# Kernel tuning notes

Hardware: AMD Instinct MI355X
Metric: run time of the kernel (lower is better)

The kernel has to match this reference:

```python
import math
import jax, jax.numpy as jnp
from jax import lax

D_MODEL = 1024
BATCH = 8
SEQ = 2048
DEPTH = 2

N_MIXERS = 2
BRANCH_WIDTH = 2 * D_MODEL
XQ_WIDTH = BRANCH_WIDTH // 4
PRIMARY_WIDTH = BRANCH_WIDTH - XQ_WIDTH
MEM_LEN = 256
X_HEADS = 4
X_HEAD_DIM = XQ_WIDTH // X_HEADS
S5_GROUP_CH = 16
S5_GROUPS = PRIMARY_WIDTH // S5_GROUP_CH
S5_STATE = 64
S5_STEP_MIN = 1e-3
S5_STEP_MAX = 1e-1
MLA_NOPE = 128
MLA_ROPE = 64
MLA_V = 128
MLA_HEADS = PRIMARY_WIDTH // MLA_V
MLA_Q_LORA = D_MODEL // 2
MLA_KV_LORA = D_MODEL // 4
ROPE_THETA = 10000.0
Q_BLOCK = 128
EPS = 1e-6
N_S5 = (DEPTH + 1) // 2
N_MLA = DEPTH // 2
S5_IN_WIDTH = PRIMARY_WIDTH + XQ_WIDTH + BRANCH_WIDTH
MLA_IN_WIDTH = MLA_Q_LORA + MLA_KV_LORA + MLA_ROPE + XQ_WIDTH + BRANCH_WIDTH


def rms_norm(x, g):
    xf = x.astype(jnp.float32)
    y = xf * lax.rsqrt(jnp.mean(xf * xf, axis=-1, keepdims=True) + EPS)
    return (y * g.astype(jnp.float32)).astype(x.dtype)


def rotary_tables(positions):
    half = MLA_ROPE // 2
    inv_freq = ROPE_THETA ** (-jnp.arange(half, dtype=jnp.float32) / half)
    ang = positions.astype(jnp.float32)[:, :, None, None] * inv_freq
    return jnp.cos(ang), jnp.sin(ang)


def rotary(x, cos, sin):
    x1, x2 = jnp.split(x.astype(jnp.float32), 2, axis=-1)
    return jnp.concatenate([x1 * cos - x2 * sin, x1 * sin + x2 * cos], axis=-1).astype(x.dtype)


def _ssm_combine(left, right):
    a_l, b_l = left
    a_r, b_r = right
    return a_l * a_r, a_r * b_l + b_r


def s5_mix(u, lam_re, lam_im, log_step, b_re, b_im, c_re, c_im, d):
    bsz, seq, _ = u.shape
    f32 = jnp.float32
    uf = u.astype(f32).reshape(bsz, seq, S5_GROUPS, S5_GROUP_CH)
    lam = lax.complex(lam_re.astype(f32), lam_im.astype(f32))
    step = jnp.exp(log_step.astype(f32))[:, None]
    a_bar = jnp.exp(lam * step)
    b_mat = lax.complex(b_re.astype(f32), b_im.astype(f32))
    c_mat = lax.complex(c_re.astype(f32), c_im.astype(f32))
    b_bar = ((a_bar - 1.0) / lam)[..., None] * b_mat
    bu = jnp.einsum('blgc,gpc->blgp', uf.astype(jnp.complex64), b_bar)
    a_seq = jnp.broadcast_to(a_bar, (1, seq) + a_bar.shape)
    _, state = lax.associative_scan(_ssm_combine, (a_seq, bu), axis=1)
    y = jnp.einsum('blgp,gcp->blgc', state, c_mat).real + d.astype(f32).reshape(S5_GROUPS, S5_GROUP_CH) * uf
    return y.reshape(bsz, seq, PRIMARY_WIDTH).astype(u.dtype)


def causal_block_attention(q, k, v, scale):
    bsz, seq, heads, dk = q.shape
    dv = v.shape[-1]
    n_blocks = seq // Q_BLOCK
    q_blocks = q.reshape(bsz, n_blocks, Q_BLOCK, heads, dk).transpose(1, 0, 2, 3, 4)
    k_pos = jnp.arange(seq)

    def one_block(args):
        q_blk, blk = args
        s = jnp.einsum('bqhd,bkhd->bhqk', q_blk, k).astype(jnp.float32) * scale
        q_pos = blk * Q_BLOCK + jnp.arange(Q_BLOCK)
        s = jnp.where(k_pos[None, :] <= q_pos[:, None], s, jnp.finfo(jnp.float32).min)
        p = jax.nn.softmax(s, axis=-1).astype(v.dtype)
        return jnp.einsum('bhqk,bkhd->bqhd', p, v)

    out = lax.map(one_block, (q_blocks, jnp.arange(n_blocks)))
    return out.transpose(1, 0, 2, 3, 4).reshape(bsz, seq, heads, dv)


def memory_attention(xq, mem, mem_norm, w_mem_kv, xq_norm, xk_norm):
    bsz, seq, _ = xq.shape
    kv = rms_norm(mem, mem_norm) @ w_mem_kv
    k, v = jnp.split(kv, 2, axis=-1)
    k = rms_norm(k.reshape(bsz, -1, X_HEADS, X_HEAD_DIM), xk_norm)
    v = v.reshape(bsz, -1, X_HEADS, X_HEAD_DIM)
    q = rms_norm(xq.reshape(bsz, seq, X_HEADS, X_HEAD_DIM), xq_norm)
    s = jnp.einsum('blhd,bmhd->bhlm', q, k).astype(jnp.float32) * (X_HEAD_DIM ** -0.5)
    p = jax.nn.softmax(s, axis=-1).astype(v.dtype)
    return jnp.einsum('bhlm,bmhd->blhd', p, v).reshape(bsz, seq, XQ_WIDTH)


def merge_branches(x, mixer_out, xq, gate, mem, w_out, mem_norm, w_mem_kv, xq_norm, xk_norm):
    mem_out = memory_attention(xq, mem, mem_norm, w_mem_kv, xq_norm, xk_norm)
    o = jnp.concatenate([mixer_out, mem_out], axis=-1) * jax.nn.silu(gate)
    return x + o @ w_out


def s5_layer(x, mem, ln, w_in, lam_re, lam_im, log_step, b_re, b_im, c_re, c_im, d, w_glu,
             w_out, mem_norm, w_mem_kv, xq_norm, xk_norm):
    proj = rms_norm(x, ln) @ w_in
    u, xq, gate = jnp.split(proj, [PRIMARY_WIDTH, PRIMARY_WIDTH + XQ_WIDTH], axis=-1)
    y = s5_mix(u, lam_re, lam_im, log_step, b_re, b_im, c_re, c_im, d)
    y_a, y_b = jnp.split(jax.nn.gelu(y) @ w_glu, 2, axis=-1)
    y = y_a * jax.nn.sigmoid(y_b)
    return merge_branches(x, y, xq, gate, mem, w_out, mem_norm, w_mem_kv, xq_norm, xk_norm)


def mla_layer(x, mem, cos, sin, ln, w_in, q_lora_norm, kv_lora_norm, w_uq, w_ukv,
              q_nope_norm, k_nope_norm, q_rope_norm, k_rope_norm,
              w_out, mem_norm, w_mem_kv, xq_norm, xk_norm):
    bsz, seq, _ = x.shape
    proj = rms_norm(x, ln) @ w_in
    o1 = MLA_Q_LORA
    o2 = o1 + MLA_KV_LORA
    o3 = o2 + MLA_ROPE
    o4 = o3 + XQ_WIDTH
    c_q, c_kv, k_rope, xq, gate = jnp.split(proj, [o1, o2, o3, o4], axis=-1)
    q = (rms_norm(c_q, q_lora_norm) @ w_uq).reshape(bsz, seq, MLA_HEADS, MLA_NOPE + MLA_ROPE)
    kv = (rms_norm(c_kv, kv_lora_norm) @ w_ukv).reshape(bsz, seq, MLA_HEADS, MLA_NOPE + MLA_V)
    q_nope, q_rope = q[..., :MLA_NOPE], q[..., MLA_NOPE:]
    k_nope, v = kv[..., :MLA_NOPE], kv[..., MLA_NOPE:]
    q_rope = rotary(rms_norm(q_rope, q_rope_norm), cos, sin)
    k_rope = rotary(rms_norm(k_rope.reshape(bsz, seq, 1, MLA_ROPE), k_rope_norm), cos, sin)
    q_full = jnp.concatenate([rms_norm(q_nope, q_nope_norm), q_rope], axis=-1)
    k_full = jnp.concatenate([rms_norm(k_nope, k_nope_norm),
                              jnp.broadcast_to(k_rope, (bsz, seq, MLA_HEADS, MLA_ROPE))], axis=-1)
    attn = causal_block_attention(q_full, k_full, v, (MLA_NOPE + MLA_ROPE) ** -0.5)
    attn = attn.reshape(bsz, seq, PRIMARY_WIDTH)
    return merge_branches(x, attn, xq, gate, mem, w_out, mem_norm, w_mem_kv, xq_norm, xk_norm)


def setup_inputs(seed: int = 0) -> dict:
    key = jax.random.key(seed)
    k = jax.random.split(key, 32)
    f32 = jnp.float32

    def w(kk, shape, fan_in):
        return jax.random.normal(kk, shape, f32) * (fan_in ** -0.5)

    def gain(kk, shape):
        return 1.0 + 0.02 * jax.random.normal(kk, shape, f32)

    x = jax.random.normal(k[0], (BATCH, SEQ, D_MODEL), f32)
    mem = jax.random.normal(k[1], (BATCH, MEM_LEN, D_MODEL), f32)
    offsets = jax.random.randint(k[2], (BATCH, 1), 0, 4096, dtype=jnp.int32)
    positions = offsets + jnp.arange(SEQ, dtype=jnp.int32)[None, :]

    lam_im_base = math.pi * jnp.arange(S5_STATE, dtype=f32)
    return {
        "x": x,
        "mem": mem,
        "positions": positions,
        "ln_gain": gain(k[3], (DEPTH, D_MODEL)),
        "w_out": w(k[4], (DEPTH, BRANCH_WIDTH, D_MODEL), BRANCH_WIDTH),
        "mem_norm": gain(k[5], (DEPTH, D_MODEL)),
        "w_mem_kv": w(k[6], (DEPTH, D_MODEL, 2 * XQ_WIDTH), D_MODEL),
        "xq_norm": gain(k[7], (DEPTH, X_HEAD_DIM)),
        "xk_norm": gain(k[8], (DEPTH, X_HEAD_DIM)),
        "s5_w_in": w(k[9], (N_S5, D_MODEL, S5_IN_WIDTH), D_MODEL),
        "s5_lambda_re": -0.5 + 0.01 * jax.random.normal(k[10], (N_S5, S5_GROUPS, S5_STATE), f32),
        "s5_lambda_im": lam_im_base + 0.01 * jax.random.normal(k[11], (N_S5, S5_GROUPS, S5_STATE), f32),
        "s5_log_step": jax.random.uniform(k[12], (N_S5, S5_GROUPS), f32,
                                          math.log(S5_STEP_MIN), math.log(S5_STEP_MAX)),
        "s5_b_re": w(k[13], (N_S5, S5_GROUPS, S5_STATE, S5_GROUP_CH), 2 * S5_GROUP_CH),
        "s5_b_im": w(k[14], (N_S5, S5_GROUPS, S5_STATE, S5_GROUP_CH), 2 * S5_GROUP_CH),
        "s5_c_re": w(k[15], (N_S5, S5_GROUPS, S5_GROUP_CH, S5_STATE), S5_STATE),
        "s5_c_im": w(k[16], (N_S5, S5_GROUPS, S5_GROUP_CH, S5_STATE), S5_STATE),
        "s5_d": jax.random.normal(k[17], (N_S5, PRIMARY_WIDTH), f32),
        "s5_w_glu": w(k[18], (N_S5, PRIMARY_WIDTH, 2 * PRIMARY_WIDTH), PRIMARY_WIDTH),
        "mla_w_in": w(k[19], (N_MLA, D_MODEL, MLA_IN_WIDTH), D_MODEL),
        "mla_q_lora_norm": gain(k[20], (N_MLA, MLA_Q_LORA)),
        "mla_kv_lora_norm": gain(k[21], (N_MLA, MLA_KV_LORA)),
        "mla_w_uq": w(k[22], (N_MLA, MLA_Q_LORA, MLA_HEADS * (MLA_NOPE + MLA_ROPE)), MLA_Q_LORA),
        "mla_w_ukv": w(k[23], (N_MLA, MLA_KV_LORA, MLA_HEADS * (MLA_NOPE + MLA_V)), MLA_KV_LORA),
        "mla_q_nope_norm": gain(k[24], (N_MLA, MLA_NOPE)),
        "mla_k_nope_norm": gain(k[25], (N_MLA, MLA_NOPE)),
        "mla_q_rope_norm": gain(k[26], (N_MLA, MLA_ROPE)),
        "mla_k_rope_norm": gain(k[27], (N_MLA, MLA_ROPE)),
    }


def reference(x, mem, positions, ln_gain, w_out, mem_norm, w_mem_kv, xq_norm, xk_norm,
              s5_w_in, s5_lambda_re, s5_lambda_im, s5_log_step, s5_b_re, s5_b_im, s5_c_re, s5_c_im,
              s5_d, s5_w_glu, mla_w_in, mla_q_lora_norm, mla_kv_lora_norm, mla_w_uq, mla_w_ukv,
              mla_q_nope_norm, mla_k_nope_norm, mla_q_rope_norm, mla_k_rope_norm):
    cos, sin = rotary_tables(positions)
    for i in range(DEPTH):
        j = i // N_MIXERS
        if i % N_MIXERS == 0:
            x = s5_layer(x, mem, ln_gain[i], s5_w_in[j], s5_lambda_re[j], s5_lambda_im[j], s5_log_step[j],
                         s5_b_re[j], s5_b_im[j], s5_c_re[j], s5_c_im[j], s5_d[j], s5_w_glu[j],
                         w_out[i], mem_norm[i], w_mem_kv[i], xq_norm[i], xk_norm[i])
        else:
            x = mla_layer(x, mem, cos, sin, ln_gain[i], mla_w_in[j], mla_q_lora_norm[j], mla_kv_lora_norm[j],
                          mla_w_uq[j], mla_w_ukv[j], mla_q_nope_norm[j], mla_k_nope_norm[j],
                          mla_q_rope_norm[j], mla_k_rope_norm[j],
                          w_out[i], mem_norm[i], w_mem_kv[i], xq_norm[i], xk_norm[i])
    return x
```

## Files before the change

### kernel.hip

```cpp
#include <hip/hip_runtime.h>
#include <hip/hip_fp16.h>
#include <hip/hip_cooperative_groups.h>
#include <cstdio>
namespace cg = cooperative_groups;

#ifndef PHMASK
#define PHMASK 0x7ff
#endif
#define PHEN(k) ((PHMASK >> (k)) & 1)
#ifndef DUPMASK
#define DUPMASK 0
#endif
#define NREP(k) (((DUPMASK >> (k)) & 1) ? 2 : 1)
#ifndef MULTI_LAUNCH
#define MULTI_LAUNCH 0
#endif

typedef _Float16 h16;
typedef h16 h16x8 __attribute__((ext_vector_type(8)));
typedef h16 h16x4 __attribute__((ext_vector_type(4)));
typedef float f32x16 __attribute__((ext_vector_type(16)));
typedef float f32x4 __attribute__((ext_vector_type(4)));
__device__ __forceinline__ float4 nt_load4(const float* p) { const f32x4 v = __builtin_nontemporal_load((const f32x4*)p); return make_float4(v[0], v[1], v[2], v[3]); }
#define MFMA16(a, b, c) __builtin_amdgcn_mfma_f32_16x16x32_f16((a), (b), (c), 0, 0, 0)
// ... 218 lines not shown
        for (int i = 0; i < 8; ++i) {
            const int r = 8 * (wave * 8 + i) + rl;
            const int c = (lane & 7) ^ ((4 * (i & 1) + (lane >> 4)) & 7);
            src[i] = (r < 128) ? A + (size_t)r * lda + c * 8 : B + (size_t)(r - 128) * ldb + c * 8;
        }
    }
    const int xs = (q >> 1) & 7;
    int fo[4];
#pragma unroll
    for (int kk = 0; kk < 4; ++kk) fo[kk] = q * 128 + (((kk * 2 + hf) ^ xs) << 4);
#define G_GLDS(stage_, k0_)                                                                                           \
    _Pragma("unroll") for (int i = 0; i < 8; ++i)                                                                     \
        __builtin_amdgcn_global_load_lds((const unsigned*)(src[i] + (k0_)), (unsigned*)(lds + (stage_) * 32768 + (wave * 8 + i) * 1024), 16, 0, 0);
#define G_FRAG(buf_, kk_, FA, FB)                                                                                     \
    FA = *(const h16x8*)(lds + (buf_) * 32768 + wave * (32 * 128) + fo[kk_]);                                         \
    _Pragma("unroll") for (int j = 0; j < 4; ++j)                                                                     \
        FB[j] = *(const h16x8*)(lds + (buf_) * 32768 + 16384 + j * (32 * 128) + fo[kk_]);
#define G_MMA(FA, FB) _Pragma("unroll") for (int j = 0; j < 4; ++j) acc[j] = SWAP ? MFMA32(FB[j], FA, acc[j]) : MFMA32(FA, FB[j], acc[j]);
#define G_STEP(buf_, kload_)                                                                                          \
    {                                                                                                                 \
        h16x8 fa0, fb0[4], fa1, fb1[4];                                                                               \
        asm volatile("s_waitcnt vmcnt(0)" ::: "memory");                                                              \
        __syncthreads();                                                                                              \
        G_GLDS((buf_) ^ 1, kload_);                                                                                   \
        G_FRAG(buf_, 0, fa0, fb0);                                                                                    \
        G_FRAG(buf_, 1, fa1, fb1);                                                                                    \
        __builtin_amdgcn_sched_barrier(0);                                                                            \
        G_MMA(fa0, fb0);                                                                                              \
        __builtin_amdgcn_sched_barrier(0);                                                                            \
        G_FRAG(buf_, 2, fa0, fb0);                                                                                    \
        __builtin_amdgcn_sched_barrier(0);                                                                            \
        G_MMA(fa1, fb1);                                                                                              \
        __builtin_amdgcn_sched_barrier(0);                                                                            \
        G_FRAG(buf_, 3, fa1, fb1);                                                                                    \
        __builtin_amdgcn_sched_barrier(0);                                                                            \
        G_MMA(fa0, fb0);                                                                                              \
        G_MMA(fa1, fb1);                                                                                              \
    }
    __syncthreads();
    G_GLDS(0, 0);
    const int klast = (nk - 1) << 6;
    for (int kt = 0; kt < nk; kt += 2) {
        { const int k0 = min((kt + 1) << 6, klast); G_STEP(0, k0); }
        { const int k1 = min((kt + 2) << 6, klast); G_STEP(1, k1); }
    }
    asm volatile("s_waitcnt vmcnt(0)" ::: "memory");
#undef G_GLDS
#undef G_FRAG
#undef G_MMA
#undef G_STEP
}

template <bool SWAP, bool AGM = false>
DI void gemm_tile256(const h16* __restrict__ A, int lda, const h16* __restrict__ B, int ldb, int K, char* lds, f32x16 (&acc)[2][4], int tid, bool prefetched = false) {
    const int lane = tid & 63, wave = __builtin_amdgcn_readfirstlane(tid >> 6), q = lane & 31, hf = lane >> 5;
#pragma unroll
    for (int hh = 0; hh < 2; ++hh)
#pragma unroll
        for (int j = 0; j < 4; ++j)
#pragma unroll
            for (int i = 0; i < 16; ++i) acc[hh][j][i] = 0.f;
    const int nk = K >> 5;
    const h16* src[6];
    {
        const int rl = lane >> 2, c = (lane & 3) ^ ((lane >> 4) & 3);
#pragma unroll
        for (int i = 0; i < 6; ++i) {
            const int r = 16 * (wave * 6 + i) + rl;
            if (AGM) src[i] = (r < 256) ? A + (size_t)(c >> 1) * TOK * 16 + (size_t)r * 16 + 8 * (c & 1) : B + (size_t)(r - 256) * ldb + c * 8;
            else src[i] = (r < 256) ? A + (size_t)r * lda + c * 8 : B + (size_t)(r - 256) * ldb + c * 8;
        }
    }
#define T_KOFF(i_, k0_) ((AGM && (16 * (wave * 6 + (i_)) < 256)) ? (size_t)(k0_) * TOK : (size_t)(k0_))
    const int xs = (q >> 2) & 3;
    const int fo0 = q * 64 + ((hf ^ xs) << 4), fo1 = q * 64 + (((2 + hf) ^ xs) << 4);
#define T_GLDS(stage_, k0_)                                                                                           \
    _Pragma("unroll") for (int i = 0; i < 6; ++i)                                                                     \
        __builtin_amdgcn_global_load_lds((const unsigned*)(src[i] + T_KOFF(i, k0_)), (unsigned*)(lds + (stage_) * 24576 + (wave * 6 + i) * 1024), 16, 0, 0);
#define T_STEP(buf_, kload_)                                                                                          \
    {                                                                                                                 \
        h16x8 fa[2][2], fb[2][4];                                                                                     \
        asm volatile("s_waitcnt vmcnt(0)" ::: "memory");                                                              \
        __syncthreads();                                                                                              \
        _Pragma("unroll") for (int hh = 0; hh < 2; ++hh) fa[0][hh] = *(const h16x8*)(lds + (buf_) * 24576 + (wave * 64 + hh * 32) * 64 + fo0); \
        _Pragma("unroll") for (int j = 0; j < 4; ++j) fb[0][j] = *(const h16x8*)(lds + (buf_) * 24576 + 16384 + (j * 32) * 64 + fo0); \
        __builtin_amdgcn_sched_barrier(0);                                                                            \
        T_GLDS((buf_) ^ 1, kload_);                                                                                   \
        _Pragma("unroll") for (int hh = 0; hh < 2; ++hh) fa[1][hh] = *(const h16x8*)(lds + (buf_) * 24576 + (wave * 64 + hh * 32) * 64 + fo1); \
        _Pragma("unroll") for (int j = 0; j < 4; ++j) fb[1][j] = *(const h16x8*)(lds + (buf_) * 24576 + 16384 + (j * 32) * 64 + fo1); \
        _Pragma("unroll") for (int kk = 0; kk < 2; ++kk)                                                              \
            _Pragma("unroll") for (int hh = 0; hh < 2; ++hh)                                                          \
                _Pragma("unroll") for (int j = 0; j < 4; ++j) acc[hh][j] = SWAP ? MFMA32(fb[kk][j], fa[kk][hh], acc[hh][j]) : MFMA32(fa[kk][hh], fb[kk][j], acc[hh][j]); \
    }
    if (!prefetched) {
        __syncthreads();
        T_GLDS(0, 0);
    }
    const int klast = (nk - 1) << 5;
    for (int kt = 0; kt < nk; kt += 2) {
        { const int k0 = min((kt + 1) << 5, klast); T_STEP(0, k0); }
        { const int k1 = min((kt + 2) << 5, klast); T_STEP(1, k1); }
    }
    asm volatile("s_waitcnt vmcnt(0)" ::: "memory");
#undef T_GLDS
#undef T_STEP
#undef T_KOFF
}
constexpr int STG256 = 38912;
template <bool AGM>
DI void gemm256_prefetch(const h16* __restrict__ A, int lda, const h16* __restrict__ B, int ldb, char* lds, int tid) {
    const int lane = tid & 63, wave = __builtin_amdgcn_readfirstlane(tid >> 6);
    const int rl = lane >> 2, c = (lane & 3) ^ ((lane >> 4) & 3);
#pragma unroll
    for (int i = 0; i < 6; ++i) {
        const int r = 16 * (wave * 6 + i) + rl;
        const h16* sp;
        if (AGM) sp = (r < 256) ? A + (size_t)(c >> 1) * TOK * 16 + (size_t)r * 16 + 8 * (c & 1) : B + (size_t)(r - 256) * ldb + c * 8;
        else sp = (r < 256) ? A + (size_t)r * lda + c * 8 : B + (size_t)(r - 256) * ldb + c * 8;
        __builtin_amdgcn_global_load_lds((const unsigned*)sp, (unsigned*)(lds + (wave * 6 + i) * 1024), 16, 0, 0);
    }
}
DI bool tile_map256(int bid, int nblk, int it, int NT, int& mt, int& nt) {
    const int x = bid & 7, li = bid >> 3, nper = nblk >> 3;
    const int n = li + it * nper;
    if (n >= 8 * NT) return false;
    mt = x * 8 + (n / (4 * NT)) * 4 + (n & 3);
    nt = (n >> 2) % NT;
    return true;
}

DI void row_scales(const h16* __restrict__ A, int K, int m0, char* lds, int tid) {
    __syncthreads();
    const int row = tid >> 1, half = tid & 1, n = K >> 1;
    const h16* ap = A + (size_t)(m0 + row) * K + half * n;
    float ss = 0.f;
    for (int c = 0; c < n; c += 8) {
        h16x8 v = *(const h16x8*)(ap + c);
#pragma unroll
        for (int e = 0; e < 8; ++e) { float f = (float)v[e]; ss += f * f; }
    }
    ss += __shfl_xor(ss, 1);
    if (half == 0) ((float*)(lds + LDS_RS))[row] = rsqrtf(ss / (float)K + EPS);
    __syncthreads();
}

DI void epi_store(const f32x16 (&acc)[4], h16* __restrict__ dst, int ld, int mrow0, int col0, int q, int hf) {
#pragma unroll
    for (int i = 0; i < 16; ++i) {
        h16* rp = dst + (size_t)(mrow0 + crow(i, hf)) * ld + col0 + q;
#pragma unroll
        for (int j = 0; j < 4; ++j) rp[32 * j] = (h16)acc[j][i];
    }
}
DI void epi_norm128(const f32x16 (&acc)[4], const float* __restrict__ gain, const float* rs, int rsrow0, h16* __restrict__ dst, size_t rowstride,
                    int q, int hf) {
    float g[4];
#pragma unroll
    for (int j = 0; j < 4; ++j) g[j] = gain[32 * j + q];
    const float* rsb = rs ? rs + rsrow0 + 4 * hf : nullptr;
    dst += (size_t)(4 * hf) * rowstride;
#pragma unroll
    for (int i = 0; i < 16; ++i) {
        const int r = (i & 3) + 8 * (i >> 2);
        const float pre = rsb ? rsb[r] : 1.f;
        float v[4]; float ss = 0.f;
#pragma unroll
        for (int j = 0; j < 4; ++j) { v[j] = acc[j][i] * pre; ss += v[j] * v[j]; }
        ss = half_sum(ss);
        const float sc = rsqrtf(ss * (1.f / 128.f) + EPS);
        h16* rp = dst + (size_t)r * rowstride + q;
#pragma unroll
        for (int j = 0; j < 4; ++j) rp[32 * j] = (h16)(v[j] * sc * g[j]);
    }
// ... 143 lines not shown
#pragma unroll
    for (int j = 0; j < 4; ++j)
#pragma unroll
        for (int g4 = 0; g4 < 4; ++g4) {
            h16x4 v;
            if (mode == 2) {
#pragma unroll
                for (int e = 0; e < 4; ++e) v[e] = (h16)siluf_(acc[j][4 * g4 + e] * pre);
            } else {
#pragma unroll
                for (int e = 0; e < 4; ++e) v[e] = (h16)(acc[j][4 * g4 + e] * sc);
            }
            *(h16x4*)(srow + 32 * j + 8 * g4) = v;
        }
    if (mode == 1) t_flush128g(stg, dst, ld, gain, lane);
    else if (ld == 0) t_flush_gm(stg, dst, lane);
    else t_flush128(stg, dst, ld, lane);
}
DI void t_rope64(const f32x16& a0, const f32x16& a1, const float* __restrict__ gain, float pre, float posf, h16* __restrict__ rowp, int hf) {
    float ss = 0.f;
#pragma unroll
    for (int i = 0; i < 16; ++i) { const float v0 = a0[i] * pre, v1 = a1[i] * pre; ss += v0 * v0 + v1 * v1; }
    ss += __shfl_xor(ss, 32);
    const float sc = rsqrtf(ss * (1.f / 64.f) + EPS) * pre;
#pragma unroll
    for (int g4 = 0; g4 < 4; ++g4) {
        h16x4 o1, o2;
#pragma unroll
        for (int e = 0; e < 4; ++e) {
            const int d = 8 * g4 + 4 * hf + e;
            const float invf = exp2f(-(float)d * 0.41524101186092029f);
            float sn, cs; fast_sincos(posf * invf, sn, cs);
            const float x1 = a0[4 * g4 + e] * sc * gain[d], x2 = a1[4 * g4 + e] * sc * gain[32 + d];
            o1[e] = (h16)(x1 * cs - x2 * sn); o2[e] = (h16)(x1 * sn + x2 * cs);
        }
        *(h16x4*)(rowp + 8 * g4 + 4 * hf) = o1;
        *(h16x4*)(rowp + 32 + 8 * g4 + 4 * hf) = o2;
    }
}

template <int DK, bool CAUSAL>
DI void attn_item(const h16* __restrict__ Qb, int qstride, const h16* __restrict__ Kn, int knstride, const h16* __restrict__ Kr,
                  const h16* __restrict__ Vt, int vtstride, int vtile, int nkt, int q0, h16* __restrict__ outb, int ostride, float sc,
                  char* lds, int tid) {
    constexpr int KSTR = (DK + 8) * 2;
    constexpr int CPK = DK / 8;
    constexpr int NKC = 64 * CPK / 256;
    constexpr int NKS = DK / 16;
    char* Ks = lds; char* Vs = lds + 64 * KSTR;
    const int lane = tid & 63, wave = __builtin_amdgcn_readfirstlane(tid >> 6), q = lane & 31, hf = lane >> 5;
    h16x8 qf[NKS];
#pragma unroll
    for (int ks = 0; ks < NKS; ++ks) qf[ks] = *(const h16x8*)(Qb + (size_t)(wave * 32 + q) * qstride + 16 * ks + 8 * hf);
    h16x8 kreg[NKC], vreg[4];
    f32x16 o[4];
#pragma unroll
    for (int j = 0; j < 4; ++j)
#pragma unroll
        for (int i = 0; i < 16; ++i) o[j][i] = 0.f;
    float m_run = -1e30f, l_run = 0.f;
    const int qw0 = q0 + wave * 32, qglob = qw0 + q;
    const int sq = swap23(q);

    const int tk_off = (tid >> 4) * knstride + (tid & 15) * 8;
    const int tr_off = (tid >> 3) * 64 + (tid & 7) * 8;
    const int tv_off = (tid >> 3) * vtstride + (tid & 7) * 8;
    const int lk_off = (tid >> 4) * KSTR + (tid & 15) * 16;
    const int lr_off = (tid >> 3) * KSTR + 256 + (tid & 7) * 16;
    const int lv_off = (tid >> 3) * 144 + (tid & 7) * 16;
#define ATT_LOAD(kt_)                                                                                                 \
    {                                                                                                                 \
        const h16* knp = Kn + (size_t)((kt_) * 64) * knstride;                                                        \
        _Pragma("unroll") for (int i = 0; i < 4; ++i) kreg[i] = *(const h16x8*)(knp + (16 * i) * knstride + tk_off);  \
        if (DK == 192) {                                                                                              \
            const h16* krp = Kr + (size_t)((kt_) * 64) * 64;                                                          \
            _Pragma("unroll") for (int i = 0; i < NKC - 4; ++i) kreg[4 + i] = *(const h16x8*)(krp + (32 * i) * 64 + tr_off); \
        }                                                                                                             \
        const h16* vp = Vt + (size_t)(kt_) * vtile;                                                                   \
        _Pragma("unroll") for (int i = 0; i < 4; ++i) vreg[i] = *(const h16x8*)(vp + (32 * i) * vtstride + tv_off);   \
    }
    ATT_LOAD(0);
    for (int kt = 0; kt < nkt; ++kt) {
        __syncthreads();
#pragma unroll
        for (int i = 0; i < 4; ++i) *(h16x8*)(Ks + lk_off + (16 * i) * KSTR) = kreg[i];
        if (DK == 192) {
#pragma unroll
            for (int i = 0; i < NKC - 4; ++i) *(h16x8*)(Ks + lr_off + (32 * i) * KSTR) = kreg[4 + i];
        }
#pragma unroll
        for (int i = 0; i < 4; ++i) *(h16x8*)(Vs + lv_off + (32 * i) * 144) = vreg[i];
        __syncthreads();
        if (kt + 1 < nkt) ATT_LOAD(kt + 1);
        const bool skip = CAUSAL && (64 * kt > qw0 + 31);
        if (!skip) {
            f32x16 s0, s1;
#pragma unroll
            for (int i = 0; i < 16; ++i) { s0[i] = 0.f; s1[i] = 0.f; }
#pragma unroll
            for (int ks = 0; ks < NKS; ++ks) {
                h16x8 k0 = *(const h16x8*)(Ks + sq * KSTR + (16 * ks + 8 * hf) * 2);
                h16x8 k1 = *(const h16x8*)(Ks + (32 + sq) * KSTR + (16 * ks + 8 * hf) * 2);
                s0 = MFMA32(k0, qf[ks], s0);
                s1 = MFMA32(k1, qf[ks], s1);
            }
            const bool needmask = CAUSAL && (64 * kt + 63 > qw0);
            float mx = -1e30f;
            if (needmask) {
#pragma unroll
                for (int i = 0; i < 16; ++i) {
                    const int key = kt * 64 + 16 * (i >> 3) + 8 * hf + (i & 7);
                    if (key > qglob) s0[i] = -1e30f;
                    if (key + 32 > qglob) s1[i] = -1e30f;
                }
            }
#pragma unroll
            for (int i = 0; i < 16; ++i) mx = fmaxf(mx, fmaxf(s0[i], s1[i]));
            mx = fmaxf(mx, __shfl_xor(mx, 32));
            const float mnew = fmaxf(m_run, mx);
            const float alpha = __builtin_amdgcn_exp2f((m_run - mnew) * sc);
            m_run = mnew;
            const float msc = mnew * sc;
            float rsum = 0.f;
#pragma unroll
            for (int i = 0; i < 16; ++i) {
                float p0 = __builtin_amdgcn_exp2f(fmaf(s0[i], sc, -msc)), p1 = __builtin_amdgcn_exp2f(fmaf(s1[i], sc, -msc));
                s0[i] = p0; s1[i] = p1; rsum += p0 + p1;
            }
            l_run = l_run * alpha + rsum;
            if (__builtin_amdgcn_ballot_w64(alpha != 1.f) != 0ull) {
#pragma unroll
                for (int j = 0; j < 4; ++j)
#pragma unroll
                    for (int i = 0; i < 16; ++i) o[j][i] *= alpha;
            }
#pragma unroll
            for (int t2 = 0; t2 < 4; ++t2) {
                h16x8 pf;
#pragma unroll
                for (int e = 0; e < 8; ++e) pf[e] = (h16)((t2 < 2) ? s0[8 * (t2 & 1) + e] : s1[8 * (t2 & 1) + e]);
#pragma unroll
                for (int j = 0; j < 4; ++j) {
                    h16x8 vf = *(const h16x8*)(Vs + (32 * j + q) * 144 + (16 * t2 + 8 * hf) * 2);
                    o[j] = MFMA32(vf, pf, o[j]);
                }
            }
        }
    }
#undef ATT_LOAD
    const float l = l_run + __shfl_xor(l_run, 32);
    const float inv = 1.f / l;
    __syncthreads();
    {
        char* stg = lds + wave * 8704;
        t_store(o, (h16*)(stg + q * 272), hf, inv);
        t_flush128_mul(stg, outb + (size_t)(wave * 32) * ostride, ostride, lane);
    }
}

DI void mem_attn_phase(const P& p, int layer, int* ctr, char* lds, int tid) {
    const h16* xq = (const h16*)(p.ws + (layer ? OFF_XQ1 : OFF_XQ0));
    const h16* mk = (const h16*)(p.ws + (layer ? OFF_MEMK1 : OFF_MEMK0));
    const h16* mvt = (const h16*)(p.ws + (layer ? OFF_MEMVT1 : OFF_MEMVT0));
    h16* obuf = (h16*)(p.ws + OFF_OBUF);
    volatile int* sitem = (volatile int*)(lds + LDS_ITEM);
    const float sc = 0.08838834764831845f * LOG2E;
    for (;;) {
        __syncthreads();
        if (tid == 0) *sitem = atomicAdd(ctr, 1);
        __syncthreads();
        const int it = *sitem;
        if (it >= 512) break;
        const int b = it >> 6, h = (it >> 4) & 3, qt = it & 15;
        const size_t row0 = (size_t)b * SEQ + qt * 128;
        attn_item<128, false>(xq + row0 * 512 + h * 128, 512, mk + (size_t)((b * 4 + h) * 256) * 128, 128, nullptr,
                              mvt + (size_t)((b * 4 + h) * 128) * 256, 256, 64, 4, 0, obuf + row0 * 2048 + 1536 + h * 128, 2048, sc, lds, tid);
    }
}

template <bool FULL>
DI void s5_seg(const P& p, int g, int bp, int s, char* ldsw, int lane) {
    const h16* u = (const h16*)(p.ws + OFF_U);
    h16* yg = (h16*)(p.ws + OFF_YG);
    const float* At = (const float*)(p.ws + OFF_S5A);
    const h16* Bt = (const h16*)(p.ws + OFF_S5B);
    const h16* Ct = (const h16*)(p.ws + OFF_S5C);
    float4* E = (float4*)(p.ws + OFF_S5E);
    const int q = lane & 31, hf = lane >> 5, c16 = lane & 15, l4 = lane >> 4;
    h16x8 bfr[4];
#pragma unroll
    for (int j = 0; j < 4; ++j) bfr[j] = *(const h16x8*)(Bt + ((size_t)g * 128 + 32 * j + q) * 16 + 8 * hf);
    const float are0 = At[(g * 64 + q) * 2], aim0 = At[(g * 64 + q) * 2 + 1];
    const float are1 = At[(g * 64 + q + 32) * 2], aim1 = At[(g * 64 + q + 32) * 2 + 1];
    float hr0 = 0.f, hi0 = 0.f, hr1 = 0.f, hi1 = 0.f;
    const size_t eidx = (size_t)((g * 4 + bp) * 16) * 64 + hf * 32 + q;
    h16x8 cfr[4];
// ... 11 lines not shown
            const float nr1 = fmaf(pr1, hr1, fmaf(-pi1, hi1, e.y)), ni1 = fmaf(pr1, hi1, fmaf(pi1, hr1, e.w));
            hr0 = nr0; hi0 = ni0; hr1 = nr1; hi1 = ni1;
        }
    }
    const int aseq = (q >> 2) & 1, att = (q & 3) + 4 * (q >> 3);
    const h16* ua = u + (size_t)g * TOK * 16 + ((size_t)(2 * bp + aseq) * SEQ + s * 128 + att) * 16 + 8 * hf;
    const float4 d4 = FULL ? *(const float4*)(p.s5_d + g * 16 + 4 * l4) : make_float4(0.f, 0.f, 0.f, 0.f);
    char* us = ldsw + 8704;
    h16x8 afn = *(const h16x8*)ua;
    for (int ch = 0; ch < 8; ++ch) {
        const h16x8 af = afn;
        if (ch + 1 < 8) afn = *(const h16x8*)(ua + (size_t)(ch + 1) * 16 * 16);
        f32x16 z;
#pragma unroll
        for (int i = 0; i < 16; ++i) z[i] = 0.f;
        f32x16 a0 = MFMA32(af, bfr[0], z), a1 = MFMA32(af, bfr[1], z), a2 = MFMA32(af, bfr[2], z), a3 = MFMA32(af, bfr[3], z);
        if (FULL) *(h16x8*)(us + (aseq * 16 + att) * 32 + hf * 16) = af;
#pragma unroll
        for (int i = 0; i < 16; ++i) {
            const float nr0 = fmaf(are0, hr0, fmaf(-aim0, hi0, a0[i]));
            const float ni0 = fmaf(are0, hi0, fmaf(aim0, hr0, a2[i]));
            const float nr1 = fmaf(are1, hr1, fmaf(-aim1, hi1, a1[i]));
            const float ni1 = fmaf(are1, hi1, fmaf(aim1, hr1, a3[i]));
            hr0 = nr0; hi0 = ni0; hr1 = nr1; hi1 = ni1;
            if (FULL) {
                h16x4 hv; hv[0] = (h16)hr0; hv[1] = (h16)hr1; hv[2] = (h16)hi0; hv[3] = (h16)hi1;
                *(h16x4*)(ldsw + (hf * 16 + i) * 272 + q * 8) = hv;
            }
        }
        if (FULL) {
            asm volatile("s_waitcnt lgkmcnt(0)" ::: "memory");
            __builtin_amdgcn_wave_barrier();
#pragma unroll
            for (int sq = 0; sq < 2; ++sq) {
                f32x4 y; y[0] = 0.f; y[1] = 0.f; y[2] = 0.f; y[3] = 0.f;
#pragma unroll
                for (int ks = 0; ks < 4; ++ks) {
                    const h16x8 hfr = *(const h16x8*)(ldsw + (sq * 16 + c16) * 272 + (32 * ks + 8 * l4) * 2);
                    y = MFMA16(cfr[ks], hfr, y);
                }
                const h16x4 uu = *(const h16x4*)(us + (sq * 16 + c16) * 32 + l4 * 8);
                h16x4 ov;
                ov[0] = (h16)geluf_(y[0] * (1.f / 1024.f) + d4.x * (float)uu[0]);
                ov[1] = (h16)geluf_(y[1] * (1.f / 1024.f) + d4.y * (float)uu[1]);
                ov[2] = (h16)geluf_(y[2] * (1.f / 1024.f) + d4.z * (float)uu[2]);
                ov[3] = (h16)geluf_(y[3] * (1.f / 1024.f) + d4.w * (float)uu[3]);
                *(h16x4*)(yg + (size_t)g * TOK * 16 + ((size_t)(2 * bp + sq) * SEQ + s * 128 + ch * 16 + c16) * 16 + 4 * l4) = ov;
            }
            asm volatile("s_waitcnt lgkmcnt(0)" ::: "memory");
            __builtin_amdgcn_wave_barrier();
        }
    }
    if (!FULL) E[eidx + (size_t)s * 64] = make_float4(hr0, hr1, hi0, hi1);
}

#define XB_TMO      128
#define XB_XCNT(j)  (256  + 64 * (j))
#define XB_XSUB(j)  (1280 + 64 * (j))
#define XB_XGEN(j)  (2304 + 64 * (j))
#define XB_TOP      3328
#define XB_TOPGEN   3392
#define XCD_BAR_WORDS 3456
#define XB_SPIN_CAP (1u << 22)
#define LAS __attribute__((address_space(3)))
DI unsigned xb_ld(unsigned* p) { return __hip_atomic_load(p, __ATOMIC_RELAXED, __HIP_MEMORY_SCOPE_AGENT); }
DI unsigned xb_add(unsigned* p, unsigned v) { return __hip_atomic_fetch_add(p, v, __ATOMIC_RELAXED, __HIP_MEMORY_SCOPE_AGENT); }
DI unsigned xb_xcc_id() { return (unsigned)__builtin_amdgcn_s_getreg((3 << 11) | 20) & 0xFu; }
#define XB_SPIN(cond, bar) do { unsigned _sp = 0; while (cond) { __builtin_amdgcn_s_sleep(1); \
    if ((++_sp & 255u) == 0u) { if (xb_ld(&(bar)[XB_TMO])) break; if (_sp > XB_SPIN_CAP) { atomicAdd(&(bar)[XB_TMO], 1u); break; } } } } while (0)
struct XcdBarrier { unsigned* bar; unsigned x; volatile LAS unsigned* st; };
DI XcdBarrier xcd_barrier_post(unsigned* bar, volatile LAS unsigned* st) {
    XcdBarrier b; b.bar = bar; b.x = xb_xcc_id(); b.st = st;
    if (threadIdx.x == 0) (void)xb_add(&bar[XB_XCNT(b.x)], 1u);
    return b;
}
DI void xcd_barrier_complete(unsigned* bar, unsigned x, unsigned& nloc, unsigned& nx) {
    const unsigned G = gridDim.x * gridDim.y * gridDim.z;
    unsigned sum, cnt, mine, sp = 0u;
    for (;;) {
        sum = 0u; cnt = 0u; mine = 0u;
#pragma unroll
        for (unsigned j = 0; j < 16; ++j) { const unsigned c = xb_ld(&bar[XB_XCNT(j)]); sum += c; cnt += (c > 0u) ? 1u : 0u; mine = (j == x) ? c : mine; }
        if (sum == G) break;
        __builtin_amdgcn_s_sleep(1);
        if ((++sp & 255u) == 0u) { if (xb_ld(&bar[XB_TMO])) break; if (sp > XB_SPIN_CAP) { atomicAdd(&bar[XB_TMO], 1u); break; } }
    }
    nloc = mine > 0u ? mine : 1u; nx = cnt > 0u ? cnt : 1u;
}
DI void xcd_barrier(const XcdBarrier& b) {
    asm volatile("s_waitcnt vmcnt(0)" ::: "memory");
    __syncthreads();
    if (threadIdx.x == 0) {
        unsigned* bar = b.bar;
        __builtin_amdgcn_s_waitcnt(0);
        unsigned nloc = b.st[0], nx = b.st[1];
        if (nloc == 0u) { xcd_barrier_complete(bar, b.x, nloc, nx); b.st[0] = nloc; b.st[1] = nx; }
        const unsigned old = xb_add(&bar[XB_XSUB(b.x)], 1u);
        const unsigned gen = old / nloc;
        if (old + 1u == (gen + 1u) * nloc) {
            __builtin_amdgcn_fence(__ATOMIC_RELEASE, "agent");
            asm volatile("s_waitcnt vmcnt(0)" ::: "memory");
            const unsigned og = xb_add(&bar[XB_TOP], 1u);
            const unsigned tg = og / nx;
            if (og + 1u == (tg + 1u) * nx) xb_add(&bar[XB_TOPGEN], 1u);
            else XB_SPIN(xb_ld(&bar[XB_TOPGEN]) == tg, bar);
            __builtin_amdgcn_fence(__ATOMIC_ACQUIRE, "agent");
// ... 49 lines not shown
            IDS
            const h16* xn = (const h16*)(p.ws + OFF_XN0);
            const h16* w = (const h16*)(p.ws + OFF_WIN0);
            for (int rep = 0; rep < NREP(1); ++rep)
            for (int it = 0;; ++it) {
                int mt, nt;
                if (!tile_map256(bid, nblk, it, 32, mt, nt)) break;
                const int m0 = mt * 256, n0 = nt * 128;
                f32x16 acc2[2][4];
                gemm_tile256<true>(xn + (size_t)m0 * DM, DM, w + (size_t)n0 * DM, DM, DM, lds, acc2, tid);
                __syncthreads();
                char* stg = lds + wave * 8704;
                const size_t rw = (size_t)(m0 + wave * 64);
                const int mode = (n0 < 1536) ? 0 : (n0 < 2048 ? 1 : 2);
                h16* dst = (n0 < 1536) ? (h16*)(p.ws + OFF_U) + (size_t)(n0 >> 4) * TOK * 16 + rw * 16
                         : (n0 < 2048) ? (h16*)(p.ws + OFF_XQ0) + rw * 512 + (n0 - 1536) : obuf + rw * 2048 + (n0 - 2048);
                const int ld = (n0 < 1536) ? 0 : (n0 < 2048 ? 512 : 2048);
                const int hstep = (n0 < 1536) ? 32 * 16 : 32 * ld;
#pragma unroll
                for (int hh = 0; hh < 2; ++hh) t_epi(acc2[hh], mode, p.xq_norm, 1.f, stg, dst + (size_t)hh * hstep, ld, q, hf, lane);
            }
            for (int t2 = bid; t2 < 256; t2 += nblk) {
                f32x16 acc[4];
                const int layer = t2 >> 7, mt = (t2 >> 3) & 15, nt = t2 & 7;
                const h16* mn = (const h16*)(p.ws + (layer ? OFF_MEMN1 : OFF_MEMN0));
                const h16* wm = (const h16*)(p.ws + (layer ? OFF_WMKV1 : OFF_WMKV0));
                const int m0 = mt * 128, b = m0 >> 8, key0 = m0 & 255;
                if (nt < 4) {
                    gemm_tile<true>(mn + (size_t)m0 * DM, DM, wm + (size_t)(nt * 128) * DM, DM, DM, lds, acc, tid);
                    h16* mk = (h16*)(p.ws + (layer ? OFF_MEMK1 : OFF_MEMK0));
                    __syncthreads();
                    char* stg = lds + wave * 8704;
                    t_norm128(acc, 1.f, (h16*)(stg + q * 272), hf);
                    t_flush128g(stg, mk + (size_t)((b * 4 + nt) * 256 + key0 + wave * 32) * 128, 128, p.xk_norm + layer * 128, lane);
                } else {
                    const int h = nt - 4;
                    gemm_tile<false>(mn + (size_t)m0 * DM, DM, wm + (size_t)(512 + h * 128) * DM, DM, DM, lds, acc, tid);
                    h16* mvt = (h16*)(p.ws + (layer ? OFF_MEMVT1 : OFF_MEMVT0)) + (size_t)((b * 4 + h) * 128) * 256 + key0 + wave * 32 + 4 * hf;
#pragma unroll
                    for (int j = 0; j < 4; ++j)
#pragma unroll
                        for (int g4 = 0; g4 < 4; ++g4) {
                            h16x4 v;
#pragma unroll
                            for (int e = 0; e < 4; ++e) v[e] = (h16)acc[j][4 * g4 + e];
                            *(h16x4*)(mvt + (size_t)(32 * j + q) * 256 + 8 * g4) = v;
                        }
                }
            }
    }
    SYNC(1)
    if (RUN(2)) {
            IDS
            for (int it = bid * 4 + wave; it < 6144; it += 4 * nblk)
                if ((it & 15) != 15) s5_seg<false>(p, it >> 6, (it >> 4) & 3, it & 15, lds + wave * 9728, lane);
            mem_attn_phase(p, 0, ctr + 0, lds, tid);
    }
    SYNC(2)
    if (RUN(3)) {
            IDS
            for (int it = bid * 4 + wave; it < 6144; it += 4 * nblk)
                s5_seg<true>(p, it >> 6, (it >> 4) & 3, it & 15, lds + wave * 9728, lane);
    }
    SYNC(3)
    if (RUN(4)) {
            IDS
            const h16* ygp = (const h16*)(p.ws + OFF_YG);
            const h16* w = (const h16*)(p.ws + OFF_WGLU);
            bool pre = false;
            for (int it = 0;; ++it) {
                int mt, nt;
                if (!tile_map256(bid, nblk, it, 24, mt, nt)) break;
                const int m0 = mt * 256;
                f32x16 acc2[2][4];
                gemm_tile256<true, true>(ygp + (size_t)m0 * 16, 0, w + (size_t)(nt * 128) * 1536, 1536, 1536, lds, acc2, tid, pre);
                __syncthreads();
                {
                    int mt2, nt2;
                    pre = tile_map256(bid, nblk, it + 1, 24, mt2, nt2);
                    if (pre) gemm256_prefetch<true>(ygp + (size_t)(mt2 * 256) * 16, 0, w + (size_t)(nt2 * 128) * 1536, 1536, lds, tid);
                }
                char* stg = lds + STG256 + wave * 8704;
#pragma unroll
                for (int hh = 0; hh < 2; ++hh) {
                    h16* srow = (h16*)(stg + q * 272) + 4 * hf;
#pragma unroll
                    for (int j = 0; j < 2; ++j)
#pragma unroll
                        for (int g4 = 0; g4 < 4; ++g4) {
                            h16x4 v;
#pragma unroll
                            for (int e = 0; e < 4; ++e) v[e] = (h16)(acc2[hh][j][4 * g4 + e] * sigmoidf_(acc2[hh][j + 2][4 * g4 + e]));
                            *(h16x4*)(srow + 32 * j + 8 * g4) = v;
                        }
                    t_flush64_mul(stg, obuf + (size_t)(m0 + wave * 64 + hh * 32) * 2048 + nt * 64, 2048, lane);
                }
            }
    }
    SYNC(4)
    if (RUN(5)) {
            IDS
            const h16* w = (const h16*)(p.ws + OFF_WOUT0);
            const float* xin = p.x;
            float* rowss = (float*)(p.ws + OFF_ROWSS);
            h16* xr = (h16*)(p.ws + OFF_XN1);
            for (int it = 0;; ++it) {
                int mt, nt;
                if (!tile_map256(bid, nblk, it, 8, mt, nt)) break;
                const int m0 = mt * 256, n0 = nt * 128;
                f32x16 acc2[2][4];
                gemm_tile256<false>(obuf + (size_t)m0 * 2048, 2048, w + (size_t)n0 * 2048, 2048, 2048, lds, acc2, tid);
                __syncthreads();
                char* stg = lds + wave * 8704;
#pragma unroll
                for (int hh = 0; hh < 2; ++hh) {
                    const int r0 = m0 + wave * 64 + hh * 32;
                    const size_t ob = (size_t)(r0 + 4 * hf) * DM + n0 + q;
                    float xv[16][4];
#pragma unroll
                    for (int i = 0; i < 16; ++i)
#pragma unroll
                        for (int j = 0; j < 4; ++j) xv[i][j] = __builtin_nontemporal_load(xin + ob + (size_t)((i & 3) + 8 * (i >> 2)) * DM + 32 * j);
#pragma unroll
                    for (int i = 0; i < 16; ++i) {
                        const int r = (i & 3) + 8 * (i >> 2);
                        float ss = 0.f;
#pragma unroll
                        for (int j = 0; j < 4; ++j) {
                            const float v = xv[i][j] + acc2[hh][j][i];
                            p.out[ob + (size_t)r * DM + 32 * j] = v;
                            *(h16*)(stg + (r + 4 * hf) * 272 + (32 * j + q) * 2) = (h16)v;
                            ss += v * v;
                        }
                        ss = half_sum(ss);
                        if (q == 0) atomicAdd(&rowss[r0 + r + 4 * hf], ss);
// ... 233 lines not shown
```

Before: 1.192 ms.

## Interleave two S5 segment scans per wave and drop GLU GEMM cross-tile prefetch

Adds a dual-segment S5 chunk-state scan that processes two independent segments per wave at once. The two recurrence chains are interleaved to hide MFMA and FMA dependency latency, and the next chunk's inputs are prefetched into registers. It also removes the cross-tile prefetch in the GLU GEMM phase and moves the staging buffer back to offset zero, which simplifies the code but loses overlap of the next tile's first load. The dual-segment path raises register pressure, and the fallback still uses the single-segment routine.

```diff
diff --git a/kernel.hip b/kernel.hip
--- a/kernel.hip
+++ b/kernel.hip
@@ -294,7 +294,7 @@
 }
 
 template <bool SWAP, bool AGM = false>
-DI void gemm_tile256(const h16* __restrict__ A, int lda, const h16* __restrict__ B, int ldb, int K, char* lds, f32x16 (&acc)[2][4], int tid, bool prefetched = false) {
+DI void gemm_tile256(const h16* __restrict__ A, int lda, const h16* __restrict__ B, int ldb, int K, char* lds, f32x16 (&acc)[2][4], int tid) {
     const int lane = tid & 63, wave = __builtin_amdgcn_readfirstlane(tid >> 6), q = lane & 31, hf = lane >> 5;
 #pragma unroll
     for (int hh = 0; hh < 2; ++hh)
@@ -334,10 +334,8 @@
             _Pragma("unroll") for (int hh = 0; hh < 2; ++hh)                                                          \
                 _Pragma("unroll") for (int j = 0; j < 4; ++j) acc[hh][j] = SWAP ? MFMA32(fb[kk][j], fa[kk][hh], acc[hh][j]) : MFMA32(fa[kk][hh], fb[kk][j], acc[hh][j]); \
     }
-    if (!prefetched) {
-        __syncthreads();
-        T_GLDS(0, 0);
-    }
+    __syncthreads();
+    T_GLDS(0, 0);
     const int klast = (nk - 1) << 5;
     for (int kt = 0; kt < nk; kt += 2) {
         { const int k0 = min((kt + 1) << 5, klast); T_STEP(0, k0); }
@@ -347,20 +345,6 @@
 #undef T_GLDS
 #undef T_STEP
 #undef T_KOFF
-}
-constexpr int STG256 = 38912;
-template <bool AGM>
-DI void gemm256_prefetch(const h16* __restrict__ A, int lda, const h16* __restrict__ B, int ldb, char* lds, int tid) {
-    const int lane = tid & 63, wave = __builtin_amdgcn_readfirstlane(tid >> 6);
-    const int rl = lane >> 2, c = (lane & 3) ^ ((lane >> 4) & 3);
-#pragma unroll
-    for (int i = 0; i < 6; ++i) {
-        const int r = 16 * (wave * 6 + i) + rl;
-        const h16* sp;
-        if (AGM) sp = (r < 256) ? A + (size_t)(c >> 1) * TOK * 16 + (size_t)r * 16 + 8 * (c & 1) : B + (size_t)(r - 256) * ldb + c * 8;
-        else sp = (r < 256) ? A + (size_t)r * lda + c * 8 : B + (size_t)(r - 256) * ldb + c * 8;
-        __builtin_amdgcn_global_load_lds((const unsigned*)sp, (unsigned*)(lds + (wave * 6 + i) * 1024), 16, 0, 0);
-    }
 }
 DI bool tile_map256(int bid, int nblk, int it, int NT, int& mt, int& nt) {
     const int x = bid & 7, li = bid >> 3, nper = nblk >> 3;
@@ -817,6 +801,58 @@
         }
     }
     if (!FULL) E[eidx + (size_t)s * 64] = make_float4(hr0, hr1, hi0, hi1);
+}
+
+DI void s5_segA2(const P& p, int ita, int itb, int lane) {
+    const h16* u = (const h16*)(p.ws + OFF_U);
+    const float* At = (const float*)(p.ws + OFF_S5A);
+    const h16* Bt = (const h16*)(p.ws + OFF_S5B);
+    float4* E = (float4*)(p.ws + OFF_S5E);
+    const int q = lane & 31, hf = lane >> 5;
+    const int aseq = (q >> 2) & 1, att = (q & 3) + 4 * (q >> 3);
+    h16x8 bfr[2][4];
+    float are0[2], aim0[2], are1[2], aim1[2], hr0[2], hi0[2], hr1[2], hi1[2];
+    const h16* ua[2];
+    size_t eo[2];
+#pragma unroll
+    for (int k = 0; k < 2; ++k) {
+        const int it = k ? itb : ita, g = it >> 6, bp = (it >> 4) & 3, sg = it & 15;
+#pragma unroll
+        for (int j = 0; j < 4; ++j) bfr[k][j] = *(const h16x8*)(Bt + ((size_t)g * 128 + 32 * j + q) * 16 + 8 * hf);
+        are0[k] = At[(g * 64 + q) * 2]; aim0[k] = At[(g * 64 + q) * 2 + 1];
+        are1[k] = At[(g * 64 + q + 32) * 2]; aim1[k] = At[(g * 64 + q + 32) * 2 + 1];
+        hr0[k] = 0.f; hi0[k] = 0.f; hr1[k] = 0.f; hi1[k] = 0.f;
+        ua[k] = u + (size_t)g * TOK * 16 + ((size_t)(2 * bp + aseq) * SEQ + sg * 128 + att) * 16 + 8 * hf;
+        eo[k] = (size_t)((g * 4 + bp) * 16 + sg) * 64 + hf * 32 + q;
+    }
+    h16x8 afn[2];
+#pragma unroll
+    for (int k = 0; k < 2; ++k) afn[k] = *(const h16x8*)ua[k];
+    for (int ch = 0; ch < 8; ++ch) {
+        f32x16 z;
+#pragma unroll
+        for (int i = 0; i < 16; ++i) z[i] = 0.f;
+        f32x16 a0[2], a1[2], a2[2], a3[2];
+#pragma unroll
+        for (int k = 0; k < 2; ++k) {
+            const h16x8 af = afn[k];
+            if (ch + 1 < 8) afn[k] = *(const h16x8*)(ua[k] + (size_t)(ch + 1) * 16 * 16);
+            a0[k] = MFMA32(af, bfr[k][0], z); a1[k] = MFMA32(af, bfr[k][1], z);
+            a2[k] = MFMA32(af, bfr[k][2], z); a3[k] = MFMA32(af, bfr[k][3], z);
+        }
+#pragma unroll
+        for (int i = 0; i < 16; ++i)
+#pragma unroll
+            for (int k = 0; k < 2; ++k) {
+                const float nr0 = fmaf(are0[k], hr0[k], fmaf(-aim0[k], hi0[k], a0[k][i]));
+                const float ni0 = fmaf(are0[k], hi0[k], fmaf(aim0[k], hr0[k], a2[k][i]));
+                const float nr1 = fmaf(are1[k], hr1[k], fmaf(-aim1[k], hi1[k], a1[k][i]));
+                const float ni1 = fmaf(are1[k], hi1[k], fmaf(aim1[k], hr1[k], a3[k][i]));
+                hr0[k] = nr0; hi0[k] = ni0; hr1[k] = nr1; hi1[k] = ni1;
+            }
+    }
+#pragma unroll
+    for (int k = 0; k < 2; ++k) E[eo[k]] = make_float4(hr0[k], hr1[k], hi0[k], hi1[k]);
 }
 
 #define XB_TMO      128
@@ -972,8 +1008,15 @@
     SYNC(1)
     if (RUN(2)) {
             IDS
-            for (int it = bid * 4 + wave; it < 6144; it += 4 * nblk)
-                if ((it & 15) != 15) s5_seg<false>(p, it >> 6, (it >> 4) & 3, it & 15, lds + wave * 9728, lane);
+            for (int it = bid * 4 + wave; it < 6144; it += 8 * nblk) {
+                const int itb = it + 4 * nblk;
+                const bool va = (it & 15) != 15, vb = itb < 6144 && (itb & 15) != 15;
+                if (va && vb) s5_segA2(p, it, itb, lane);
+                else {
+                    if (va) s5_seg<false>(p, it >> 6, (it >> 4) & 3, it & 15, lds + wave * 9728, lane);
+                    if (vb) s5_seg<false>(p, itb >> 6, (itb >> 4) & 3, itb & 15, lds + wave * 9728, lane);
+                }
+            }
             mem_attn_phase(p, 0, ctr + 0, lds, tid);
     }
     SYNC(2)
@@ -987,20 +1030,14 @@
             IDS
             const h16* ygp = (const h16*)(p.ws + OFF_YG);
             const h16* w = (const h16*)(p.ws + OFF_WGLU);
-            bool pre = false;
             for (int it = 0;; ++it) {
                 int mt, nt;
                 if (!tile_map256(bid, nblk, it, 24, mt, nt)) break;
                 const int m0 = mt * 256;
                 f32x16 acc2[2][4];
-                gemm_tile256<true, true>(ygp + (size_t)m0 * 16, 0, w + (size_t)(nt * 128) * 1536, 1536, 1536, lds, acc2, tid, pre);
+                gemm_tile256<true, true>(ygp + (size_t)m0 * 16, 0, w + (size_t)(nt * 128) * 1536, 1536, 1536, lds, acc2, tid);
                 __syncthreads();
-                {
-                    int mt2, nt2;
-                    pre = tile_map256(bid, nblk, it + 1, 24, mt2, nt2);
-                    if (pre) gemm256_prefetch<true>(ygp + (size_t)(mt2 * 256) * 16, 0, w + (size_t)(nt2 * 128) * 1536, 1536, lds, tid);
-                }
-                char* stg = lds + STG256 + wave * 8704;
+                char* stg = lds + wave * 8704;
 #pragma unroll
                 for (int hh = 0; hh < 2; ++hh) {
                     h16* srow = (h16*)(stg + q * 272) + 4 * hf;
```

Result: no change. 1.188 ms (-0.4%).

## Load attention V tiles straight to LDS and drop GLU GEMM prefetch

Applied to the files above, without the earlier changes.

In the attention kernel, V tiles are now copied with global_load_lds directly into a double-buffered, XOR-swizzled LDS region. This replaces the old path of loading into registers and then storing to LDS, which should cut register pressure and VGPR-to-LDS store traffic. The read addressing is changed to match the new swizzle. Separately, the cross-tile prefetch in the GLU GEMM phase is removed and its staging buffer goes back to offset zero, trading lost overlap for simpler code and possibly less LDS use.

```diff
diff --git a/kernel.hip b/kernel.hip
--- a/kernel.hip
+++ b/kernel.hip
@@ -294,7 +294,7 @@
 }
 
 template <bool SWAP, bool AGM = false>
-DI void gemm_tile256(const h16* __restrict__ A, int lda, const h16* __restrict__ B, int ldb, int K, char* lds, f32x16 (&acc)[2][4], int tid, bool prefetched = false) {
+DI void gemm_tile256(const h16* __restrict__ A, int lda, const h16* __restrict__ B, int ldb, int K, char* lds, f32x16 (&acc)[2][4], int tid) {
     const int lane = tid & 63, wave = __builtin_amdgcn_readfirstlane(tid >> 6), q = lane & 31, hf = lane >> 5;
 #pragma unroll
     for (int hh = 0; hh < 2; ++hh)
@@ -334,10 +334,8 @@
             _Pragma("unroll") for (int hh = 0; hh < 2; ++hh)                                                          \
                 _Pragma("unroll") for (int j = 0; j < 4; ++j) acc[hh][j] = SWAP ? MFMA32(fb[kk][j], fa[kk][hh], acc[hh][j]) : MFMA32(fa[kk][hh], fb[kk][j], acc[hh][j]); \
     }
-    if (!prefetched) {
-        __syncthreads();
-        T_GLDS(0, 0);
-    }
+    __syncthreads();
+    T_GLDS(0, 0);
     const int klast = (nk - 1) << 5;
     for (int kt = 0; kt < nk; kt += 2) {
         { const int k0 = min((kt + 1) << 5, klast); T_STEP(0, k0); }
@@ -347,20 +345,6 @@
 #undef T_GLDS
 #undef T_STEP
 #undef T_KOFF
-}
-constexpr int STG256 = 38912;
-template <bool AGM>
-DI void gemm256_prefetch(const h16* __restrict__ A, int lda, const h16* __restrict__ B, int ldb, char* lds, int tid) {
-    const int lane = tid & 63, wave = __builtin_amdgcn_readfirstlane(tid >> 6);
-    const int rl = lane >> 2, c = (lane & 3) ^ ((lane >> 4) & 3);
-#pragma unroll
-    for (int i = 0; i < 6; ++i) {
-        const int r = 16 * (wave * 6 + i) + rl;
-        const h16* sp;
-        if (AGM) sp = (r < 256) ? A + (size_t)(c >> 1) * TOK * 16 + (size_t)r * 16 + 8 * (c & 1) : B + (size_t)(r - 256) * ldb + c * 8;
-        else sp = (r < 256) ? A + (size_t)r * lda + c * 8 : B + (size_t)(r - 256) * ldb + c * 8;
-        __builtin_amdgcn_global_load_lds((const unsigned*)sp, (unsigned*)(lds + (wave * 6 + i) * 1024), 16, 0, 0);
-    }
 }
 DI bool tile_map256(int bid, int nblk, int it, int NT, int& mt, int& nt) {
     const int x = bid & 7, li = bid >> 3, nper = nblk >> 3;
@@ -610,7 +594,7 @@
     h16x8 qf[NKS];
 #pragma unroll
     for (int ks = 0; ks < NKS; ++ks) qf[ks] = *(const h16x8*)(Qb + (size_t)(wave * 32 + q) * qstride + 16 * ks + 8 * hf);
-    h16x8 kreg[NKC], vreg[4];
+    h16x8 kreg[NKC];
     f32x16 o[4];
 #pragma unroll
     for (int j = 0; j < 4; ++j)
@@ -622,10 +606,12 @@
 
     const int tk_off = (tid >> 4) * knstride + (tid & 15) * 8;
     const int tr_off = (tid >> 3) * 64 + (tid & 7) * 8;
-    const int tv_off = (tid >> 3) * vtstride + (tid & 7) * 8;
+    const int vrow = 32 * wave + (lane >> 3);
+    const int voff_e = vrow * vtstride + (((lane & 7) ^ (lane >> 4)) << 3);
+    const int voff_o = (vrow + 8) * vtstride + (((lane & 7) ^ ((4 + (lane >> 4)) & 7)) << 3);
+    const int vxs = (q >> 1) & 7;
     const int lk_off = (tid >> 4) * KSTR + (tid & 15) * 16;
     const int lr_off = (tid >> 3) * KSTR + 256 + (tid & 7) * 16;
-    const int lv_off = (tid >> 3) * 144 + (tid & 7) * 16;
 #define ATT_LOAD(kt_)                                                                                                 \
     {                                                                                                                 \
         const h16* knp = Kn + (size_t)((kt_) * 64) * knstride;                                                        \
@@ -635,7 +621,8 @@
             _Pragma("unroll") for (int i = 0; i < NKC - 4; ++i) kreg[4 + i] = *(const h16x8*)(krp + (32 * i) * 64 + tr_off); \
         }                                                                                                             \
         const h16* vp = Vt + (size_t)(kt_) * vtile;                                                                   \
-        _Pragma("unroll") for (int i = 0; i < 4; ++i) vreg[i] = *(const h16x8*)(vp + (32 * i) * vtstride + tv_off);   \
+        _Pragma("unroll") for (int i = 0; i < 4; ++i)                                                                 \
+            __builtin_amdgcn_global_load_lds((const unsigned*)(vp + ((i & 1) ? voff_o : voff_e) + (i >> 1) * 16 * vtstride), (unsigned*)(Vs + ((kt_) & 1) * 16384 + (wave * 4 + i) * 1024), 16, 0, 0); \
     }
     ATT_LOAD(0);
     for (int kt = 0; kt < nkt; ++kt) {
@@ -646,8 +633,7 @@
 #pragma unroll
             for (int i = 0; i < NKC - 4; ++i) *(h16x8*)(Ks + lr_off + (32 * i) * KSTR) = kreg[4 + i];
         }
-#pragma unroll
-        for (int i = 0; i < 4; ++i) *(h16x8*)(Vs + lv_off + (32 * i) * 144) = vreg[i];
+        asm volatile("s_waitcnt vmcnt(0)" ::: "memory");
         __syncthreads();
         if (kt + 1 < nkt) ATT_LOAD(kt + 1);
         const bool skip = CAUSAL && (64 * kt > qw0 + 31);
@@ -699,7 +685,7 @@
                 for (int e = 0; e < 8; ++e) pf[e] = (h16)((t2 < 2) ? s0[8 * (t2 & 1) + e] : s1[8 * (t2 & 1) + e]);
 #pragma unroll
                 for (int j = 0; j < 4; ++j) {
-                    h16x8 vf = *(const h16x8*)(Vs + (32 * j + q) * 144 + (16 * t2 + 8 * hf) * 2);
+                    h16x8 vf = *(const h16x8*)(Vs + (kt & 1) * 16384 + (32 * j + q) * 128 + (((2 * t2 + hf) ^ vxs) << 4));
                     o[j] = MFMA32(vf, pf, o[j]);
                 }
             }
@@ -987,20 +973,14 @@
             IDS
             const h16* ygp = (const h16*)(p.ws + OFF_YG);
             const h16* w = (const h16*)(p.ws + OFF_WGLU);
-            bool pre = false;
             for (int it = 0;; ++it) {
                 int mt, nt;
                 if (!tile_map256(bid, nblk, it, 24, mt, nt)) break;
                 const int m0 = mt * 256;
                 f32x16 acc2[2][4];
-                gemm_tile256<true, true>(ygp + (size_t)m0 * 16, 0, w + (size_t)(nt * 128) * 1536, 1536, 1536, lds, acc2, tid, pre);
+                gemm_tile256<true, true>(ygp + (size_t)m0 * 16, 0, w + (size_t)(nt * 128) * 1536, 1536, 1536, lds, acc2, tid);
                 __syncthreads();
-                {
-                    int mt2, nt2;
-                    pre = tile_map256(bid, nblk, it + 1, 24, mt2, nt2);
-                    if (pre) gemm256_prefetch<true>(ygp + (size_t)(mt2 * 256) * 16, 0, w + (size_t)(nt2 * 128) * 1536, 1536, lds, tid);
-                }
-                char* stg = lds + STG256 + wave * 8704;
+                char* stg = lds + wave * 8704;
 #pragma unroll
                 for (int hh = 0; hh < 2; ++hh) {
                     h16* srow = (h16*)(stg + q * 272) + 4 * hf;
```

Measured after the change: 1.184 ms. Within noise of the previous version (-0.7%).
